# Kernel tuning notes

Hardware: AMD Instinct MI355X
Metric: run time of the kernel (lower is better)

The kernel has to match this reference:

```python
import math
import jax, jax.numpy as jnp
from jax import lax
import numpy as np

D_MODEL = 1024
BATCH = 16
SEQ = 2048
DEPTH = 1

MEM_LEN = 256

SSM_WIDTH = 512
SSM_GROUP = 16
SSM_GROUPS = SSM_WIDTH // SSM_GROUP
SSM_STATE = 64
SSM_DT_MIN = 1e-3
SSM_DT_MAX = 1e-1
SSM_EIG_CLIP = -1e-4

N_HEADS = 16
N_KV_HEADS = 4
HEAD_DIM = 64
GQA_GROUP = N_HEADS // N_KV_HEADS
CMP_BLOCK = 32
CMP_STRIDE = 16
CMP_HIDDEN = 256
SLC_BLOCK = 64
SLC_TOP_N = 8
WINDOW = 512
Q_BLOCK = 64
SEL_BIG = 1e9

X_HEADS = 4
X_HEAD_DIM = D_MODEL // X_HEADS

D_FF = 256 * ((8 * D_MODEL + 3 * 256 - 1) // (3 * 256))

DEEPNORM_ALPHA = (2.0 * DEPTH) ** 0.25
DEEPNORM_BETA = (8.0 * DEPTH) ** -0.25
LN_EPS = 1e-5

Q_WIDTH = N_HEADS * HEAD_DIM
KV_WIDTH = 2 * N_KV_HEADS * HEAD_DIM
IN_SPLITS = (SSM_WIDTH, Q_WIDTH, KV_WIDTH, KV_WIDTH, KV_WIDTH, 3 * N_HEADS, 2 * D_MODEL)
IN_WIDTH = sum(IN_SPLITS)


def _layer_norm(x, g, b):
    xf = x.astype(jnp.float32)
    mu = jnp.mean(xf, axis=-1, keepdims=True)
    var = jnp.mean(jnp.square(xf - mu), axis=-1, keepdims=True)
    return ((xf - mu) * lax.rsqrt(var + LN_EPS) * g + b).astype(x.dtype)


def _masked_softmax(s, mask):
    s = jnp.where(mask, s, -jnp.inf)
    m = jnp.max(s, axis=-1, keepdims=True)
    m = jnp.where(jnp.isfinite(m), m, 0.0)
    p = jnp.exp(s - m)
    return p / jnp.maximum(jnp.sum(p, axis=-1, keepdims=True), 1e-30)


def _alibi_slopes():
    h = jnp.arange(1, N_HEADS + 1, dtype=jnp.float32)
    return jnp.exp2(-8.0 * h / N_HEADS)


def _s5_branch(u, a_re, a_im, b_re, b_im, c_re, c_im, d_skip, log_dt, w_glu, b_glu, w_o):
    bsz, L, _ = u.shape
    uf = u.astype(jnp.float32)
    ug = uf.reshape(bsz, L, SSM_GROUPS, SSM_GROUP)
    lam_re = jnp.minimum(a_re.astype(jnp.float32), SSM_EIG_CLIP)
    lam_im = a_im.astype(jnp.float32)
    dt = jnp.exp(log_dt.astype(jnp.float32))[:, None]
    mag = jnp.exp(lam_re * dt)
    lb_re = mag * jnp.cos(lam_im * dt)
    lb_im = mag * jnp.sin(lam_im * dt)
    den = jnp.square(lam_re) + jnp.square(lam_im)
    nr = lb_re - 1.0
    f_re = (nr * lam_re + lb_im * lam_im) / den
    f_im = (lb_im * lam_re - nr * lam_im) / den
    br = b_re.astype(jnp.float32)
    bi = b_im.astype(jnp.float32)
    bb_re = f_re[..., None] * br - f_im[..., None] * bi
    bb_im = f_re[..., None] * bi + f_im[..., None] * br
    bu_re = jnp.einsum('blgc,gnc->blgn', ug, bb_re)
    bu_im = jnp.einsum('blgc,gnc->blgn', ug, bb_im)
    shape_a = (1, L, SSM_GROUPS, SSM_STATE)
    a_seq_re = jnp.broadcast_to(lb_re[None, None], shape_a)
    a_seq_im = jnp.broadcast_to(lb_im[None, None], shape_a)

    def combine(e1, e2):
        a1r, a1i, b1r, b1i = e1
        a2r, a2i, b2r, b2i = e2
        return (a1r * a2r - a1i * a2i,
                a1r * a2i + a1i * a2r,
                a2r * b1r - a2i * b1i + b2r,
                a2r * b1i + a2i * b1r + b2i)

    _, _, h_re, h_im = lax.associative_scan(combine, (a_seq_re, a_seq_im, bu_re, bu_im), axis=1)
    y = (jnp.einsum('blgn,gcn->blgc', h_re, c_re.astype(jnp.float32))
         - jnp.einsum('blgn,gcn->blgc', h_im, c_im.astype(jnp.float32)))
    y = y.reshape(bsz, L, SSM_WIDTH) + d_skip.astype(jnp.float32) * uf
    g = jax.nn.gelu(y)
    y = g * jax.nn.sigmoid(g @ w_glu.astype(jnp.float32) + b_glu.astype(jnp.float32))
    return y.astype(u.dtype) @ w_o


def _nsa_branch(q, kv_cmp, kv_slc, kv_win, gate_logits, cmp_pos, cmp_w1, cmp_b1, cmp_w2, w_o):
    bsz, L = q.shape[0], q.shape[1]
    n_cmp = L // CMP_STRIDE - CMP_BLOCK // CMP_STRIDE + 1
    n_slc = L // SLC_BLOCK
    n_sel = min(SLC_TOP_N, n_slc)
    scale = HEAD_DIM ** -0.5
    slopes = _alibi_slopes().reshape(N_KV_HEADS, GQA_GROUP)

    kv = jnp.moveaxis(kv_cmp, 2, 0)
    chunks = kv.reshape(2, bsz, L // CMP_STRIDE, CMP_STRIDE, N_KV_HEADS, HEAD_DIM)
    blocks = jnp.concatenate([chunks[:, :, r:r + n_cmp] for r in range(CMP_BLOCK // CMP_STRIDE)], axis=3)
    blocks = blocks + cmp_pos[:, None, None, :, None, :]
    flat = jnp.moveaxis(blocks, 3, 4).reshape(2, bsz, n_cmp, N_KV_HEADS, CMP_BLOCK * HEAD_DIM)
    hid = jax.nn.gelu(jnp.einsum('zbnhf,zfe->zbnhe', flat, cmp_w1) + cmp_b1[:, None, None, None, :])
    comp = jnp.einsum('zbnhe,zed->zbnhd', hid, cmp_w2)
    k_c, v_c = comp[0], comp[1]
    cmp_start = jnp.arange(n_cmp) * CMP_STRIDE
    cmp_end = cmp_start + CMP_BLOCK - 1
    slc_start = jnp.arange(n_slc) * SLC_BLOCK
    overlap = ((cmp_start[:, None] < slc_start[None, :] + SLC_BLOCK)
               & (cmp_end[:, None] >= slc_start[None, :])).astype(jnp.float32)

    k_s = kv_slc[:, :, 0].reshape(bsz, n_slc, SLC_BLOCK, N_KV_HEADS, HEAD_DIM).transpose(0, 3, 1, 2, 4)
    v_s = kv_slc[:, :, 1].reshape(bsz, n_slc, SLC_BLOCK, N_KV_HEADS, HEAD_DIM).transpose(0, 3, 1, 2, 4)

    pad = ((0, 0), (WINDOW, 0), (0, 0), (0, 0))
    k_w = jnp.pad(kv_win[:, :, 0], pad)
    v_w = jnp.pad(kv_win[:, :, 1], pad)

    qg = q.reshape(bsz, L, N_KV_HEADS, GQA_GROUP, HEAD_DIM)
    b_idx = jnp.arange(bsz)[:, None, None, None]
    h_idx = jnp.arange(N_KV_HEADS)[None, :, None, None]
    blk = jnp.arange(n_slc)
    in_blk = jnp.arange(SLC_BLOCK)
    win_off = jnp.arange(WINDOW + Q_BLOCK) - WINDOW

    def query_block(c):
        t0 = c * Q_BLOCK
        t = t0 + jnp.arange(Q_BLOCK)
        qc = lax.dynamic_slice_in_dim(qg, t0, Q_BLOCK, axis=1)

        s = jnp.einsum('bqhgd,bnhd->bhgqn', qc, k_c, preferred_element_type=jnp.float32) * scale
        dist = t[:, None] - cmp_end[None, :]
        s = s - slopes[:, :, None, None] * dist
        p_cmp = _masked_softmax(s, dist >= 0)
        o_cmp = jnp.einsum('bhgqn,bnhd->bqhgd', p_cmp, v_c)

        imp = jnp.einsum('bhgqn,nj->bhqj', p_cmp, overlap)
        cur = t // SLC_BLOCK
        forced = (blk[None, :] == 0) | (blk[None, :] == cur[:, None]) | (blk[None, :] == cur[:, None] - 1)
        future = blk[None, :] * SLC_BLOCK > t[:, None]
        imp = jnp.where(forced, SEL_BIG, jnp.where(future, -SEL_BIG, imp))
        _, idx = lax.top_k(imp, n_sel)
        k_sel = k_s[b_idx, h_idx, idx].reshape(bsz, N_KV_HEADS, Q_BLOCK, n_sel * SLC_BLOCK, HEAD_DIM)
        v_sel = v_s[b_idx, h_idx, idx].reshape(bsz, N_KV_HEADS, Q_BLOCK, n_sel * SLC_BLOCK, HEAD_DIM)
        s_pos = (idx[..., None] * SLC_BLOCK + in_blk).reshape(bsz, N_KV_HEADS, Q_BLOCK, n_sel * SLC_BLOCK)
        dist = t[:, None] - s_pos
        s = jnp.einsum('bqhgd,bhqsd->bhgqs', qc, k_sel, preferred_element_type=jnp.float32) * scale
        s = s - slopes[:, :, None, None] * dist[:, :, None]
        p = _masked_softmax(s, (dist >= 0)[:, :, None])
        o_slc = jnp.einsum('bhgqs,bhqsd->bqhgd', p, v_sel)

        k_wc = lax.dynamic_slice_in_dim(k_w, t0, WINDOW + Q_BLOCK, axis=1)
        v_wc = lax.dynamic_slice_in_dim(v_w, t0, WINDOW + Q_BLOCK, axis=1)
        w_pos = t0 + win_off
        dist = t[:, None] - w_pos[None, :]
        mask = (dist >= 0) & (dist < WINDOW) & (w_pos[None, :] >= 0)
        s = jnp.einsum('bqhgd,bkhd->bhgqk', qc, k_wc, preferred_element_type=jnp.float32) * scale
        s = s - slopes[:, :, None, None] * dist
        p = _masked_softmax(s, mask)
        o_win = jnp.einsum('bhgqk,bkhd->bqhgd', p, v_wc)
        return jnp.stack([o_cmp, o_slc, o_win], axis=0).astype(q.dtype)

    o = lax.map(query_block, jnp.arange(L // Q_BLOCK))
    o = jnp.moveaxis(o, 0, 2).reshape(3, bsz, L, N_HEADS, HEAD_DIM)
    g = jax.nn.sigmoid(gate_logits.astype(jnp.float32)).reshape(bsz, L, N_HEADS, 3)
    o = jnp.einsum('zblhd,blhz->blhd', o, g)
    return o.reshape(bsz, L, Q_WIDTH).astype(q.dtype) @ w_o


def _memory_cross_attention(h, mem, w_q, w_kv, w_o):
    bsz, L, _ = h.shape
    m = mem.shape[1]
    q = (h @ w_q).reshape(bsz, L, X_HEADS, X_HEAD_DIM)
    kv = (mem @ w_kv).reshape(bsz, m, 2, X_HEADS, X_HEAD_DIM)
    s = jnp.einsum('blhd,bmhd->bhlm', q, kv[:, :, 0], preferred_element_type=jnp.float32) * (X_HEAD_DIM ** -0.5)
    p = jax.nn.softmax(s, axis=-1)
    o = jnp.einsum('bhlm,bmhd->blhd', p, kv[:, :, 1]).astype(h.dtype)
    return o.reshape(bsz, L, D_MODEL) @ w_o


def _swiglu(h, w_in, w_out):
    gate, up = jnp.split(h @ w_in, 2, axis=-1)
    return (jax.nn.silu(gate) * up) @ w_out


def setup_inputs(seed: int = 0) -> dict:
    key = jax.random.key(seed)
    keys = iter(jax.random.split(key, 40))

    def nrm(shape, std):
        return std * jax.random.normal(next(keys), shape, jnp.float32)

    G, N = SSM_GROUPS, SSM_STATE
    n_idx = jnp.arange(N, dtype=jnp.float32)
    return {
        "x": nrm((BATCH, SEQ, D_MODEL), 1.0),
        "mem": nrm((BATCH, MEM_LEN, D_MODEL), 1.0),
        "ln_emb_g": 1.0 + nrm((D_MODEL,), 0.02),
        "ln_emb_b": nrm((D_MODEL,), 0.02),
        "w_in": nrm((DEPTH, D_MODEL, IN_WIDTH), D_MODEL ** -0.5),
        "ssm_a_re": -0.5 + nrm((DEPTH, G, N), 0.01),
        "ssm_a_im": jnp.pi * n_idx + nrm((DEPTH, G, N), 0.01),
        "ssm_b_re": nrm((DEPTH, G, N, SSM_GROUP), (2.0 * SSM_GROUP) ** -0.5),
        "ssm_b_im": nrm((DEPTH, G, N, SSM_GROUP), (2.0 * SSM_GROUP) ** -0.5),
        "ssm_c_re": nrm((DEPTH, G, SSM_GROUP, N), (2.0 * N) ** -0.5),
        "ssm_c_im": nrm((DEPTH, G, SSM_GROUP, N), (2.0 * N) ** -0.5),
        "ssm_d": nrm((DEPTH, SSM_WIDTH), 1.0),
        "ssm_log_dt": jax.random.uniform(next(keys), (DEPTH, G), jnp.float32,
                                         minval=math.log(SSM_DT_MIN), maxval=math.log(SSM_DT_MAX)),
# ... rest of the reference not shown
```

## Files before the change

kernel.hip:

```cpp
#include <hip/hip_runtime.h>
#include <hip/hip_cooperative_groups.h>
#include <cstdio>
#include <cstdint>
namespace cg = cooperative_groups;

typedef unsigned short bf16_t;
typedef short bf16x8 __attribute__((ext_vector_type(8)));
typedef float f32x4 __attribute__((ext_vector_type(4)));
typedef unsigned u32x4 __attribute__((ext_vector_type(4)));
typedef unsigned u32x2 __attribute__((ext_vector_type(2)));
#define DEV __device__ __forceinline__

constexpr int T_ = 32768, L_ = 2048;
constexpr float LOG2E = 1.4426950408889634f;
constexpr float ALPHA = 1.189207115002721f;
constexpr float LN_EPS = 1e-5f;
constexpr float NEG = -1e30f;
constexpr int LDS_BYTES = 147456;
constexpr int NTHR = 512, NWAVE = 8;
constexpr size_t MiB = 1048576;

constexpr size_t O_WIN_T = 0;
constexpr size_t O_WGLU_T = O_WIN_T + 5376ull * 1024 * 2;
constexpr size_t O_WSOUT_T = O_WGLU_T + 512ull * 512 * 2;
constexpr size_t O_W1_T = O_WSOUT_T + 1024ull * 512 * 2;
constexpr size_t O_W2_T = O_W1_T + 2ull * 256 * 2048 * 2;
constexpr size_t O_WNOUT_T = O_W2_T + 2ull * 256 * 256 * 2;
constexpr size_t O_WOUT_T = O_WNOUT_T + 2 * MiB;
constexpr size_t O_WXQ_T = O_WOUT_T + 2 * MiB;
constexpr size_t O_WXKV_T = O_WXQ_T + 2 * MiB;
constexpr size_t O_WXO_T = O_WXKV_T + 4 * MiB;
constexpr size_t O_WFIN_T = O_WXO_T + 2 * MiB;
constexpr size_t O_WFOUT_T = O_WFIN_T + 5632ull * 1024 * 2;
constexpr size_t O_BT1 = O_WFOUT_T + 1024ull * 2816 * 2;
constexpr size_t O_MTW = O_BT1 + 8 * MiB;
constexpr size_t O_KC = O_MTW + 20 * MiB;
constexpr size_t O_VCT = O_KC + 1 * MiB;
constexpr size_t O_GN = O_VCT + 1 * MiB;
constexpr size_t O_ST0 = O_GN + 6 * MiB;
constexpr size_t O_ST1 = O_ST0 + 262144;
constexpr size_t O_ST2 = O_ST1 + 262144;
constexpr size_t O_BIAS2 = O_ST2 + 262144;
constexpr size_t O_BPART = O_BIAS2 + 4096;
constexpr size_t O_BAR = O_BPART + 32768;
constexpr size_t O_A = 81 * MiB;
constexpr size_t O_KVC = O_A;
constexpr size_t O_KS = O_A + 32 * MiB;
constexpr size_t O_VST = O_A + 48 * MiB;
constexpr size_t O_KW = O_A + 64 * MiB;
constexpr size_t O_VWT = O_A + 80 * MiB;
constexpr size_t O_GB = O_A + 96 * MiB;
constexpr size_t O_MIXIN = O_A;
constexpr size_t O_MEMB = O_A + 64 * MiB;
constexpr size_t O_XK = O_A + 72 * MiB;
constexpr size_t O_XVT = O_A + 80 * MiB;
constexpr size_t O_V2 = O_A;
constexpr size_t O_B = O_A + 128 * MiB;
constexpr size_t O_SS = O_B;
constexpr size_t O_HID = O_B + 16 * MiB;
constexpr size_t O_Y = O_B + 64 * MiB;
constexpr size_t O_GM = O_Y;
constexpr size_t O_V1 = O_Y;
constexpr size_t O_X = O_Y + 128 * MiB;
constexpr size_t O_QB = O_X;
constexpr size_t O_UH = O_X + 64 * MiB;
constexpr size_t O_YS = O_X + 64 * MiB;
constexpr size_t O_FB = O_Y;
constexpr size_t WS_NEED = O_X + 104 * MiB;
static_assert(O_BAR + 16384 <= O_A, "F region overflow");

struct P {
    const float* in[33];
    float* out;
    unsigned char* ws;
    int ph_lo, ph_hi, coop, pad;
};

DEV int get_tid() { int t = threadIdx.x; asm volatile("" : "+v"(t)); return t; }
DEV int get_bid() { int t = blockIdx.x; asm volatile("" : "+s"(t)); return t; }
typedef __bf16 bf2_t __attribute__((ext_vector_type(2)));
typedef float f32x2_t __attribute__((ext_vector_type(2)));
DEV unsigned cvt_pk_bf16(float lo, float hi) { const f32x2_t f = {lo, hi}; const bf2_t r = __builtin_convertvector(f, bf2_t); return __builtin_bit_cast(unsigned, r); }
DEV bf16_t f2bf(float v) { return (bf16_t)(cvt_pk_bf16(v, 0.f) & 0xffffu); }
DEV float bf2f(unsigned v) { return __uint_as_float(v << 16); }
DEV float bflo(unsigned w) { return __uint_as_float(w << 16); }
DEV float bfhi(unsigned w) { return __uint_as_float(w & 0xffff0000u); }
DEV float fexp2(float x) { return __builtin_amdgcn_exp2f(x); }
DEV float frcp(float x) { return __builtin_amdgcn_rcpf(x); }
DEV float sigmoidf_(float x) { return frcp(1.f + fexp2(-x * LOG2E)); }
DEV float gelu_tanh(float x) { const float u = 0.7978845608028654f * (x + 0.044715f * x * x * x); return x * frcp(1.f + fexp2(-2.f * LOG2E * u)); }
DEV void st_bf4(bf16_t* p, float a, float b, float c, float d) { u32x2 w; w.x = cvt_pk_bf16(a, b); w.y = cvt_pk_bf16(c, d); *(u32x2*)p = w; }
DEV f32x4 ld_bf4(const bf16_t* p) { const u32x2 w = *(const u32x2*)p; return (f32x4){bflo(w.x), bfhi(w.x), bflo(w.y), bfhi(w.y)}; }
DEV float wred_sum(float v) {
#pragma unroll
    for (int o = 32; o >= 1; o >>= 1) v += __shfl_xor(v, o);
    return v;
}

DEV void ln_pass(const float* src, const float* g, const float* b, bf16_t* dstb, float* stats, float* dstf) {
    const int lane = get_tid() & 63, wid = get_tid() >> 6;
    const int nw = gridDim.x * NWAVE;
    for (int row = get_bid() * NWAVE + wid; row < T_; row += nw) {
        const f32x4* p = (const f32x4*)(src + (size_t)row * 1024);
        f32x4 v[4];
#pragma unroll
        for (int i = 0; i < 4; ++i) v[i] = p[lane + 64 * i];
        float s = 0.f;
#pragma unroll
        for (int i = 0; i < 4; ++i) s += (v[i][0] + v[i][1]) + (v[i][2] + v[i][3]);
        s = wred_sum(s);
        const float mu = s * (1.f / 1024.f);
        float q = 0.f;
#pragma unroll
        for (int i = 0; i < 4; ++i) { const f32x4 d = v[i] - mu; q += (d[0] * d[0] + d[1] * d[1]) + (d[2] * d[2] + d[3] * d[3]); }
        q = wred_sum(q);
        const float rstd = 1.0f / sqrtf(q * (1.f / 1024.f) + LN_EPS);
        if (stats && lane == 0) { stats[row * 2] = mu; stats[row * 2 + 1] = rstd; }
#pragma unroll
        for (int i = 0; i < 4; ++i) {
            const int col = (lane + 64 * i) * 4;
            const f32x4 gg = *(const f32x4*)(g + col), bb = *(const f32x4*)(b + col);
            const f32x4 y = (v[i] - mu) * rstd * gg + bb;
            if (dstb) st_bf4(dstb + (size_t)row * 1024 + col, y[0], y[1], y[2], y[3]);
            if (dstf) *(f32x4*)(dstf + (size_t)row * 1024 + col) = y;
        }
    }
}

DEV int colmap(int mode, int n) {
    if (mode == 0) return n;
    if (mode == 1) return n < 3072 ? n : (n < 5120 ? n + 48 : (n < 5168 ? n - 5120 + 3072 : -1));
    if (mode == 2) { const int blk = n >> 5, r = n & 31; return r < 16 ? blk * 16 + r : 2816 + blk * 16 + (r - 16); }
    return n < 64 ? n : -1;
}
DEV void conv_job(const float* src, int ldsrc, int K, int N, bf16_t* dst, int mode, unsigned char* lds, int& cursor) {
    const int tid = get_tid(), lane = tid & 63, gw = get_bid() * NWAVE + (tid >> 6), nw = gridDim.x * NWAVE;
    const int kb = K / 32, nitem = (N / 64) * kb;
    for (int t = (gw + nw - (cursor % nw)) % nw; t < nitem; t += nw) {
        const int k0 = (t % kb) * 32, n = (t / kb) * 64 + lane;
        const int sc = colmap(mode, n);
        float e[32];
#pragma unroll
        for (int r = 0; r < 32; ++r) e[r] = sc >= 0 ? src[(size_t)(k0 + r) * ldsrc + sc] : 0.f;
#pragma unroll
        for (int q = 0; q < 4; ++q) { u32x4 w; w.x = cvt_pk_bf16(e[8 * q], e[8 * q + 1]); w.y = cvt_pk_bf16(e[8 * q + 2], e[8 * q + 3]); w.z = cvt_pk_bf16(e[8 * q + 4], e[8 * q + 5]); w.w = cvt_pk_bf16(e[8 * q + 6], e[8 * q + 7]);
            *(u32x4*)(dst + (size_t)n * K + k0 + 8 * q) = w; }
    }
    cursor += nitem;
}

struct SsmIn { const float *a_re, *a_im, *b_re, *b_im, *c_re, *c_im, *log_dt; };
DEV void lb_pow(const SsmIn& s, int g, int n, float p, float& re, float& im) {
    const float lre = fminf(s.a_re[g * 64 + n], -1e-4f), lim = s.a_im[g * 64 + n], dt = expf(s.log_dt[g]);
    const float mag = expf(lre * dt * p); float sn, cs; sincosf(lim * dt * p, &sn, &cs);
    re = mag * cs; im = mag * sn;
}
DEV void bbar(const SsmIn& s, int g, int n, int c, float& re, float& im) {
    const float lre = fminf(s.a_re[g * 64 + n], -1e-4f), lim = s.a_im[g * 64 + n], dt = expf(s.log_dt[g]);
    const float mag = expf(lre * dt); float sn, cs; sincosf(lim * dt, &sn, &cs);
    const float sh = sinf(0.5f * lim * dt);
    const float nr = expm1f(lre * dt) - mag * 2.f * sh * sh, lbi = mag * sn;
    const float den = lre * lre + lim * lim;
    const float fre = (nr * lre + lbi * lim) / den, fim = (lbi * lre - nr * lim) / den;
    const float br = s.b_re[(g * 64 + n) * 16 + c], bi = s.b_im[(g * 64 + n) * 16 + c];
    re = fre * br - fim * bi; im = fre * bi + fim * br;
}
DEV void ssm_prep(const SsmIn& s, bf16_t* BT1, bf16_t* MTW, unsigned char* lds) {
    const int tid = get_tid();
    float* pw = (float*)lds;
    float* bb = pw + 33 * 128;
    float* cc = bb + 2048;
    float* fn = cc + 2048;
    float* km = fn + 128;
    for (int job = get_bid(); job < 512; job += gridDim.x) {
        const int g = job >> 4, pt = job & 15;
        __syncthreads();
        for (int e = tid; e < 33 * 64; e += NTHR) { float pr, pi; lb_pow(s, g, e & 63, (float)(e >> 6), pr, pi); pw[e * 2] = pr; pw[e * 2 + 1] = pi; }
        if (tid < 64) {
            const int n = tid;
            const float lre = fminf(s.a_re[g * 64 + n], -1e-4f), lim = s.a_im[g * 64 + n], dt = expf(s.log_dt[g]);
            const float mag = expf(lre * dt); float sn, cs; sincosf(lim * dt, &sn, &cs);
            const float sh = sinf(0.5f * lim * dt);
            const float nr = expm1f(lre * dt) - mag * 2.f * sh * sh, lbi = mag * sn;
            const float den = lre * lre + lim * lim;
            fn[n * 2] = (nr * lre + lbi * lim) / den; fn[n * 2 + 1] = (lbi * lre - nr * lim) / den;
        }
        for (int e = tid; e < 1024; e += NTHR) { const int c = e >> 6, n = e & 63; cc[e * 2] = s.c_re[(g * 16 + c) * 64 + n]; cc[e * 2 + 1] = s.c_im[(g * 16 + c) * 64 + n]; }
        __syncthreads();
        for (int e = tid; e < 1024; e += NTHR) { const int n = e >> 4; const float fre = fn[n * 2], fim = fn[n * 2 + 1];
            const float br = s.b_re[(g * 64) * 16 + e], bi = s.b_im[(g * 64) * 16 + e];
            bb[e * 2] = fre * br - fim * bi; bb[e * 2 + 1] = fre * bi + fim * br; }
        __syncthreads();
        for (int i = tid; i < 4096; i += NTHR) { const int e = pt * 4096 + i, nn = e >> 9, kk = e & 511, n = nn & 63, sidx = kk >> 4, c = kk & 15;
            const float pr = pw[((31 - sidx) * 64 + n) * 2], pi = pw[((31 - sidx) * 64 + n) * 2 + 1], br = bb[(n * 16 + c) * 2], bi = bb[(n * 16 + c) * 2 + 1];
            BT1[(size_t)g * 131072 + e] = f2bf((nn >> 6) ? (pr * bi + pi * br) : (pr * br - pi * bi)); }
        for (int i = tid; i < 4096; i += NTHR) BT1[(size_t)g * 131072 + 65536 + pt * 4096 + i] = 0;
        for (int i = tid; i < 4096; i += NTHR) { const int e = pt * 4096 + i, nn = e & 127, r = e >> 7, n = nn & 63, tau = r >> 4, c = r & 15;
            const float pr = pw[((tau + 1) * 64 + n) * 2], pi = pw[((tau + 1) * 64 + n) * 2 + 1], cr = cc[(c * 64 + n) * 2], ci = cc[(c * 64 + n) * 2 + 1];
            MTW[((size_t)g * 512 + r) * 640 + 512 + nn] = f2bf((nn >> 6) ? -(cr * pi + ci * pr) : (cr * pr - ci * pi)); }
        for (int i = tid; i < 32 * 512; i += NTHR) { const int r = pt * 32 + (i >> 9), kk = i & 511; if ((kk >> 4) > (r >> 4)) MTW[((size_t)g * 512 + r) * 640 + kk] = 0; }
        if (tid < 256) for (int dd = 0; dd < 2; ++dd) { const int d = 2 * pt + dd, c = tid >> 4, c2 = tid & 15; float acc = 0.f;
            for (int n = 0; n < 64; ++n) { const float cr = cc[(c * 64 + n) * 2], ci = cc[(c * 64 + n) * 2 + 1], pr = pw[(d * 64 + n) * 2], pi = pw[(d * 64 + n) * 2 + 1];
                const float xr = cr * pr - ci * pi, xi = cr * pi + ci * pr; acc += xr * bb[(n * 16 + c2) * 2] - xi * bb[(n * 16 + c2) * 2 + 1]; }
            km[dd * 256 + tid] = acc; }
        __syncthreads();
        if (tid < 256) for (int dd = 0; dd < 2; ++dd) { const int d = 2 * pt + dd; const bf16_t v = f2bf(km[dd * 256 + tid]); const int c = tid >> 4, c2 = tid & 15;
            for (int sidx = 0; sidx + d < 32; ++sidx) MTW[((size_t)g * 512 + (sidx + d) * 16 + c) * 640 + sidx * 16 + c2] = v; }
    }
    __syncthreads();
}
DEV void ssm_scan(const SsmIn& s, const float* SS, bf16_t* UH) {
    for (int idx = get_bid() * NTHR + get_tid(); idx < 32768; idx += gridDim.x * NTHR) {
        const int n = idx & 63, b = (idx >> 6) & 15, g = idx >> 10;
        float ar, ai; lb_pow(s, g, n, 32.f, ar, ai);
        float hr = 0.f, hi = 0.f;
        const size_t row0 = (size_t)(g * 16 + b) * 64;
#pragma unroll 8
        for (int k = 0; k < 64; ++k) {
            UH[(row0 + k) * 640 + 512 + n] = f2bf(hr); UH[(row0 + k) * 640 + 576 + n] = f2bf(hi);
            const float sr = SS[(row0 + k) * 128 + n], si = SS[(row0 + k) * 128 + 64 + n];
            const float nr = ar * hr - ai * hi + sr, ni = ar * hi + ai * hr + si;
            hr = nr; hi = ni;
        }
    }
}

struct GemmP { const bf16_t* A; const bf16_t* Bt; int lda, ldb, MT, NT, KT, nbatch; };
#define GLAS __attribute__((address_space(3)))
template <int WM, class Addr, class Epi>
DEV void gemm_run(const GemmP p, const Addr ad, const Epi epi, unsigned char* lds_) {
    constexpr int TM = 32 * WM, ABYTES = TM * 64, STAGE = ABYTES + 16384, NST = 4, NLA = WM / 4, NL = NLA + 2;
    GLAS unsigned char* lds = (GLAS unsigned char*)lds_;
    const int tid = get_tid(), lane = tid & 63, wid = __builtin_amdgcn_readfirstlane(tid >> 6), wr = wid >> 2, wc = wid & 3, l15 = lane & 15, quad = lane >> 4;
    int nx, x, jx, stride;
    { volatile GLAS unsigned* cw = (volatile GLAS unsigned*)(lds + LDS_BYTES - 16);
      const int nloc = (int)cw[0], nxc = (int)cw[1], rank = (int)cw[2], xcc = (int)cw[3];
      if (nloc > 0 && xcc < nxc && rank < nloc) { nx = nxc; x = xcc; jx = rank; stride = nloc; }
      else { nx = 1; x = 0; jx = get_bid(); stride = gridDim.x; } }
    nx = __builtin_amdgcn_readfirstlane(nx); x = __builtin_amdgcn_readfirstlane(x); jx = __builtin_amdgcn_readfirstlane(jx); stride = __builtin_amdgcn_readfirstlane(stride);
    const int MTT = p.MT / (WM / 4), NTT = p.NT / 2;
    const int SRtot = (p.nbatch * MTT) / 8, per = 8 * NTT, KT = p.KT * 2;
    int offA[NLA], offB[2];
#pragma unroll
    for (int i = 0; i < NLA; ++i) { const int slot = (wid + 8 * i) * 64 + lane, row = slot >> 2, c = (slot & 3) ^ ((row >> 2) & 3); offA[i] = row * p.lda + c * 8; }
#pragma unroll
    for (int i = 0; i < 2; ++i) { const int slot = (wid + 8 * i) * 64 + lane, row = slot >> 2, c = (slot & 3) ^ ((row >> 2) & 3); offB[i] = row * p.ldb + c * 8; }
    const int swz = ((quad ^ (l15 >> 2)) & 3) * 16;
    const int aoff = (wr * (WM * 16) + l15) * 64 + swz, boff = ABYTES + (wc * 64 + l15) * 64 + swz;
    int ls = jx, lkt = 0; const bf16_t* lA = nullptr; const bf16_t* lB = nullptr; bool lvalid;
#define GEMM_DECODE_L() do { const int q_ = ls / per, rem_ = ls % per, sr_ = x + nx * q_; lvalid = sr_ < SRtot; if (lvalid) { const int R_ = sr_ * 8 + (rem_ & 7), b_ = R_ / MTT; \
        lA = p.A + ad.a_off(b_) + (size_t)((R_ % MTT) * TM) * p.lda; lB = p.Bt + ad.b_off(b_) + (size_t)((rem_ >> 3) * 256) * p.ldb; } } while (0)
#define GEMM_ISSUE(stg) do { _Pragma("unroll") for (int i_ = 0; i_ < NLA; ++i_) \
        __builtin_amdgcn_global_load_lds((const unsigned*)(lA + offA[i_] + lkt * 32), (GLAS unsigned*)(lds + (stg) * STAGE + (wid + 8 * i_) * 1024), 16, 0, 0); \
        _Pragma("unroll") for (int i_ = 0; i_ < 2; ++i_) \
        __builtin_amdgcn_global_load_lds((const unsigned*)(lB + offB[i_] + lkt * 32), (GLAS unsigned*)(lds + (stg) * STAGE + ABYTES + (wid + 8 * i_) * 1024), 16, 0, 0); \
        ++issued; if (++lkt == KT) { lkt = 0; ls += stride; GEMM_DECODE_L(); } } while (0)
    GEMM_DECODE_L();
    int issued = 0;
    asm volatile("s_waitcnt vmcnt(0)" ::: "memory");
    __syncthreads();
#pragma unroll 1
    for (int t = 0; t < NST - 1; ++t) if (lvalid) GEMM_ISSUE(t);
    f32x4 acc[WM][4];
#pragma unroll
    for (int i = 0; i < WM; ++i)
#pragma unroll
        for (int j = 0; j < 4; ++j) acc[i][j] = (f32x4){0.f, 0.f, 0.f, 0.f};
    int cs = jx, ckt = 0, cst = 0; bool drain = false;
#pragma unroll 1
    for (int it = 0; it < issued; ++it) {
        const int y = issued - it - 1;
        if (drain || y == 0) asm volatile("s_waitcnt vmcnt(0)" ::: "memory");
        else if (WM == 8) { if (y == 1) asm volatile("s_waitcnt vmcnt(4)" ::: "memory"); else asm volatile("s_waitcnt vmcnt(8)" ::: "memory"); }
        else { if (y == 1) asm volatile("s_waitcnt vmcnt(3)" ::: "memory"); else asm volatile("s_waitcnt vmcnt(6)" ::: "memory"); }
        drain = false;
        __builtin_amdgcn_s_barrier();
        asm volatile("" ::: "memory");
        { const int nst = cst == 0 ? NST - 1 : cst - 1;
          if (lvalid) GEMM_ISSUE(nst); }
        asm volatile("" ::: "memory");
        const GLAS unsigned char* st = lds + cst * STAGE;
        cst = cst + 1 == NST ? 0 : cst + 1;
        bf16x8 af[WM], bfr[4];
#pragma unroll
        for (int i = 0; i < 4; ++i) bfr[i] = *(const GLAS bf16x8*)(st + boff + i * 1024);
#pragma unroll
        for (int i = 0; i < WM; ++i) af[i] = *(const GLAS bf16x8*)(st + aoff + i * 1024);
#pragma unroll
        for (int mi = 0; mi < WM; ++mi)
#pragma unroll
            for (int ni = 0; ni < 4; ++ni) acc[mi][ni] = __builtin_amdgcn_mfma_f32_16x16x32_bf16(bfr[ni], af[mi], acc[mi][ni], 0, 0, 0);
        if (++ckt == KT) {
            const int q_ = cs / per, rem_ = cs % per, R_ = (x + nx * q_) * 8 + (rem_ & 7);
#pragma unroll
            for (int h = 0; h < WM / 4; ++h)
                epi(reinterpret_cast<const f32x4 (&)[4][4]>(acc[4 * h]), R_ / MTT, (R_ % MTT) * TM + wr * (WM * 16) + h * 64, (rem_ >> 3) * 256 + wc * 64, l15, quad);
#pragma unroll
            for (int i = 0; i < WM; ++i)
#pragma unroll
                for (int j = 0; j < 4; ++j) acc[i][j] = (f32x4){0.f, 0.f, 0.f, 0.f};
            ckt = 0; cs += stride; drain = true;
        }
    }
    asm volatile("s_waitcnt vmcnt(0) lgkmcnt(0)" ::: "memory");
    __syncthreads();
#undef GEMM_DECODE_L
#undef GEMM_ISSUE
}
struct AddrNone { DEV size_t a_off(int) const { return 0; } DEV size_t b_off(int) const { return 0; } };
struct AddrStride { size_t as, bs; DEV size_t a_off(int b) const { return as * b; } DEV size_t b_off(int b) const { return bs * b; } };
struct AddrCmp1 { DEV size_t a_off(int b) const { return (size_t)b * 2048 * 64; } DEV size_t b_off(int b) const { return (size_t)((b >> 2) & 1) * 256 * 2048; } };
struct AddrCmp2 { DEV size_t a_off(int b) const { return (size_t)b * 128 * 256; } DEV size_t b_off(int b) const { return (size_t)((b >> 2) & 1) * 256 * 256; } };

#define EPI_ARGS const f32x4 (&acc)[4][4], int batch, int m0, int n0, int l15, int quad
struct EpiIn {
    bf16_t *UH, *Qb, *KVC, *KS, *VST, *KW, *VWT, *GM; float* GN;
    DEV void operator()(EPI_ARGS) const {
#pragma unroll
        for (int mi = 0; mi < 4; ++mi) {
            const int t = m0 + mi * 16 + l15, b = t >> 11, tt = t & 2047;
#pragma unroll
            for (int ni = 0; ni < 4; ++ni) {
                const f32x4 v = acc[mi][ni];
                const int c = n0 + ni * 16 + quad * 4;
                if (n0 < 512) {
                    const int g = c >> 4;
                    st_bf4(UH + ((size_t)((g * 16 + b) * 64 + (tt >> 5))) * 640 + (tt & 31) * 16 + (c & 15), v[0], v[1], v[2], v[3]);
                } else if (n0 < 1536) {
                    const float sc = 0.125f * LOG2E;
                    st_bf4(Qb + (size_t)t * 1024 + (c - 512), v[0] * sc, v[1] * sc, v[2] * sc, v[3] * sc);
                } else if (n0 < 2048) {
                    const int cc = c - 1536, z = cc >> 8, h = (cc >> 6) & 3, d = cc & 63;
                    st_bf4(KVC + ((size_t)(((b * 2 + z) * 4 + h) * 2048 + tt)) * 64 + d, v[0], v[1], v[2], v[3]);
                } else if (n0 < 3072) {
                    const int cc = (c - 2048) & 511, isw = (c - 2048) >> 9, h = (cc >> 6) & 3, d = cc & 63;
                    if (cc < 256) st_bf4((isw ? KW : KS) + ((size_t)((b * 4 + h) * 2048 + tt)) * 64 + d, v[0], v[1], v[2], v[3]);
                    else { bf16_t* o = (isw ? VWT : VST) + ((size_t)((b * 4 + h) * 64 + d)) * 2048 + tt;
#pragma unroll
                        for (int i = 0; i < 4; ++i) o[(size_t)i * 2048] = f2bf(v[i]); }
                } else if (n0 < 5120) {
                    st_bf4(GM + (size_t)t * 2048 + (c - 3072), sigmoidf_(v[0]), sigmoidf_(v[1]), sigmoidf_(v[2]), sigmoidf_(v[3]));
                } else {
                    const int cc = c - 5120;
                    if (cc < 48) *(f32x4*)(GN + (size_t)t * 48 + cc) = (f32x4){sigmoidf_(v[0]), sigmoidf_(v[1]), sigmoidf_(v[2]), sigmoidf_(v[3])};
                }
            }
        }
    }
};
struct EpiXkv {
    bf16_t *XK, *XVT;
    DEV void operator()(EPI_ARGS) const {
#pragma unroll
        for (int mi = 0; mi < 4; ++mi) {
            const int r = m0 + mi * 16 + l15, b = r >> 8, m = r & 255;
#pragma unroll
            for (int ni = 0; ni < 4; ++ni) {
                const f32x4 v = acc[mi][ni]; const int c = n0 + ni * 16 + quad * 4;
                if (n0 < 1024) st_bf4(XK + (size_t)r * 1024 + c, v[0], v[1], v[2], v[3]);
                else { const int cc = c - 1024, h = cc >> 8, d = cc & 255; bf16_t* o = XVT + ((size_t)((b * 4 + h) * 256 + d)) * 256 + m;
#pragma unroll
                    for (int i = 0; i < 4; ++i) o[i * 256] = f2bf(v[i]); }
            }
        }
    }
};
struct EpiSsmA { float* SS;
    DEV void operator()(EPI_ARGS) const {
        if (n0 >= 128) return;
#pragma unroll
        for (int mi = 0; mi < 4; ++mi)
#pragma unroll
            for (int ni = 0; ni < 4; ++ni) *(f32x4*)(SS + ((size_t)batch * 1024 + m0 + mi * 16 + l15) * 128 + n0 + ni * 16 + quad * 4) = acc[mi][ni];
    }
};
struct EpiCmp1 { bf16_t* HID; const float* bias2;
    DEV void operator()(EPI_ARGS) const {
        const int z = (batch >> 2) & 1;
#pragma unroll
        for (int ni = 0; ni < 4; ++ni) {
            const int c = n0 + ni * 16 + quad * 4; const f32x4 bv = *(const f32x4*)(bias2 + z * 256 + c);
#pragma unroll
            for (int mi = 0; mi < 4; ++mi) { const f32x4 v = acc[mi][ni] + bv;
                st_bf4(HID + ((size_t)batch * 128 + m0 + mi * 16 + l15) * 256 + c, gelu_tanh(v[0]), gelu_tanh(v[1]), gelu_tanh(v[2]), gelu_tanh(v[3])); }
        }
    }
};
struct EpiCmp2 { bf16_t *KC, *VCT;
    DEV void operator()(EPI_ARGS) const {
        if (n0 >= 64) return;
        const int z = (batch >> 2) & 1, bh = (batch >> 3) * 4 + (batch & 3);
#pragma unroll
        for (int mi = 0; mi < 4; ++mi) { const int r = m0 + mi * 16 + l15;
#pragma unroll
            for (int ni = 0; ni < 4; ++ni) { const f32x4 v = acc[mi][ni]; const int c = n0 + ni * 16 + quad * 4;
                if (z == 0) st_bf4(KC + ((size_t)bh * 128 + r) * 64 + c, v[0], v[1], v[2], v[3]);
                else {
#pragma unroll
                    for (int i = 0; i < 4; ++i) VCT[((size_t)bh * 64 + c + i) * 128 + r] = f2bf(v[i]); } } }
    }
};
struct EpiSsmB { const bf16_t* UH; const float* dskip; bf16_t* GB;
    DEV void operator()(EPI_ARGS) const {
#pragma unroll
        for (int mi = 0; mi < 4; ++mi) { const int r = m0 + mi * 16 + l15, b = r >> 6, k = r & 63;
#pragma unroll
            for (int ni = 0; ni < 4; ++ni) { const int col = n0 + ni * 16 + quad * 4, tau = col >> 4, c = col & 15;
                const f32x4 u = ld_bf4(UH + ((size_t)batch * 1024 + r) * 640 + col);
                const f32x4 dv = *(const f32x4*)(dskip + batch * 16 + c);
                const f32x4 y = acc[mi][ni] + dv * u;
                st_bf4(GB + ((size_t)(b * 2048 + k * 32 + tau)) * 512 + batch * 16 + c, gelu_tanh(y[0]), gelu_tanh(y[1]), gelu_tanh(y[2]), gelu_tanh(y[3])); } }
    }
};
struct EpiGlu { const bf16_t* GB; const float* bglu; bf16_t* YS;
    DEV void operator()(EPI_ARGS) const {
#pragma unroll
        for (int ni = 0; ni < 4; ++ni) { const int c = n0 + ni * 16 + quad * 4; const f32x4 bv = *(const f32x4*)(bglu + c);
#pragma unroll
            for (int mi = 0; mi < 4; ++mi) { const size_t o = (size_t)(m0 + mi * 16 + l15) * 512 + c; const f32x4 g = ld_bf4(GB + o); const f32x4 v = acc[mi][ni] + bv;
                st_bf4(YS + o, g[0] * sigmoidf_(v[0]), g[1] * sigmoidf_(v[1]), g[2] * sigmoidf_(v[2]), g[3] * sigmoidf_(v[3])); } }
    }
};
struct EpiSout { const bf16_t* GM; bf16_t* P1;
    DEV void operator()(EPI_ARGS) const {
#pragma unroll
        for (int mi = 0; mi < 4; ++mi) { const size_t t = m0 + mi * 16 + l15;
#pragma unroll
            for (int ni = 0; ni < 4; ++ni) { const int c = n0 + ni * 16 + quad * 4; const f32x4 g = ld_bf4(GM + t * 2048 + c); const f32x4 v = acc[mi][ni] * g;
                st_bf4(P1 + t * 1024 + c, v[0], v[1], v[2], v[3]); } }
    }
};
struct EpiNout { const bf16_t* GM; const bf16_t* P1; bf16_t* MIX;
    DEV void operator()(EPI_ARGS) const {
#pragma unroll
        for (int mi = 0; mi < 4; ++mi) { const size_t t = m0 + mi * 16 + l15;
#pragma unroll
            for (int ni = 0; ni < 4; ++ni) { const int c = n0 + ni * 16 + quad * 4; const f32x4 g = ld_bf4(GM + t * 2048 + 1024 + c); const f32x4 v = acc[mi][ni] * g + ld_bf4(P1 + t * 1024 + c);
                st_bf4(MIX + t * 1024 + c, v[0], v[1], v[2], v[3]); } }
    }
};
struct EpiRes { const float* src; const float* stats; const float* g; const float* b; float* dst;
    DEV void operator()(EPI_ARGS) const {
#pragma unroll
        for (int mi = 0; mi < 4; ++mi) { const size_t t = m0 + mi * 16 + l15; const float mu = stats[t * 2], rs = stats[t * 2 + 1];
#pragma unroll
            for (int ni = 0; ni < 4; ++ni) { const int c = n0 + ni * 16 + quad * 4;
                const f32x4 xv = *(const f32x4*)(src + t * 1024 + c), gg = *(const f32x4*)(g + c), bb = *(const f32x4*)(b + c);
                *(f32x4*)(dst + t * 1024 + c) = ((xv - mu) * rs * gg + bb) * ALPHA + acc[mi][ni]; } }
    }
};
struct EpiScaleBf { bf16_t* O; int ldc; float sc;
    DEV void operator()(EPI_ARGS) const {
#pragma unroll
        for (int mi = 0; mi < 4; ++mi)
#pragma unroll
            for (int ni = 0; ni < 4; ++ni) { const f32x4 v = acc[mi][ni] * sc; st_bf4(O + (size_t)(m0 + mi * 16 + l15) * ldc + n0 + ni * 16 + quad * 4, v[0], v[1], v[2], v[3]); }
    }
};
struct EpiFfnIn { bf16_t* FB;
    DEV void operator()(EPI_ARGS) const {
#pragma unroll
        for (int mi = 0; mi < 4; ++mi) { const size_t t = m0 + mi * 16 + l15;
#pragma unroll
            for (int pp = 0; pp < 2; ++pp) { const f32x4 ga = acc[mi][2 * pp], up = acc[mi][2 * pp + 1]; const int j = (n0 + pp * 32) / 2 + quad * 4;
                st_bf4(FB + t * 2816 + j, ga[0] * sigmoidf_(ga[0]) * up[0], ga[1] * sigmoidf_(ga[1]) * up[1], ga[2] * sigmoidf_(ga[2]) * up[2], ga[3] * sigmoidf_(ga[3]) * up[3]); } }
    }
};

DEV float qmax(float v) { auto a = __builtin_amdgcn_permlane16_swap(__float_as_uint(v), __float_as_uint(v), false, false); v = fmaxf(__uint_as_float(a[0]), __uint_as_float(a[1]));
    auto b = __builtin_amdgcn_permlane32_swap(__float_as_uint(v), __float_as_uint(v), false, false); return fmaxf(__uint_as_float(b[0]), __uint_as_float(b[1])); }
DEV float qsum(float v) { auto a = __builtin_amdgcn_permlane16_swap(__float_as_uint(v), __float_as_uint(v), false, false); v = __uint_as_float(a[0]) + __uint_as_float(a[1]);
    auto b = __builtin_amdgcn_permlane32_swap(__float_as_uint(v), __float_as_uint(v), false, false); return __uint_as_float(b[0]) + __uint_as_float(b[1]); }
DEV bf16x8 pack_p(const f32x4& a, const f32x4& b) { u32x4 w; w.x = cvt_pk_bf16(a[0], a[1]); w.y = cvt_pk_bf16(a[2], a[3]); w.z = cvt_pk_bf16(b[0], b[1]); w.w = cvt_pk_bf16(b[2], b[3]); return __builtin_bit_cast(bf16x8, w); }
DEV void st_vt(unsigned char* rowbase, int e, const u32x4& v) {
    const int grp = e >> 2, ep = e & 3, a = ep >> 1, qp = (ep & 1) * 2;
    unsigned char* o = rowbase + grp * 64 + (qp * 8 + a * 4) * 2;
    *(u32x2*)o = (u32x2){v.x, v.y}; *(u32x2*)(o + 16) = (u32x2){v.z, v.w};
}

struct NsaCtx { const bf16_t *Qb, *KC, *VCT, *KS, *VST, *KW, *VWT; const float* GN; bf16_t* ON; };
constexpr float MINIT = -1e20f;

template <int MODE, bool BOUND>
DEV void nsa_tile(const unsigned char* Kl, const unsigned char* Vl, const bf16x8 (&Qf)[2][2], f32x4 (&O)[2][4], float (&m)[2], float (&l)[2],
                  const float (&slope)[2], int dist0, bool sel, int l15, int quad) {
    const float d0f = (float)dist0;
#pragma unroll
    for (int g = 0; g < 2; ++g) {
        f32x4 S[4];
#pragma unroll
        for (int kt = 0; kt < 4; ++kt) { S[kt] = (f32x4){0.f, 0.f, 0.f, 0.f};
#pragma unroll
            for (int ks = 0; ks < 2; ++ks) { const bf16x8 kf = *(const bf16x8*)(Kl + (kt * 16 + l15) * 144 + ks * 64 + quad * 16); S[kt] = __builtin_amdgcn_mfma_f32_16x16x32_bf16(kf, Qf[g][ks], S[kt], 0, 0, 0); } }
        float base = -slope[g] * d0f;
        if (MODE == 0) base = sel ? base : NEG;
        typedef float f2 __attribute__((ext_vector_type(2)));
        const f2 sl_lo = {0.f, slope[g]}, sl_hi = {2.f * slope[g], 3.f * slope[g]};
        float tmax = NEG;
        f2 Slo[4], Shi[4];
#pragma unroll
        for (int kt = 0; kt < 4; ++kt) {
            const float bk = fmaf(slope[g], (float)(16 * kt), base);
            f2 lo = (f2){S[kt][0], S[kt][1]} + (sl_lo + bk), hi = (f2){S[kt][2], S[kt][3]} + (sl_hi + bk);
            if (BOUND) {
#pragma unroll
                for (int i = 0; i < 4; ++i) { const int cc = 16 * kt + i; bool v = cc <= dist0; if (MODE == 1) v = v && (cc > dist0 - 512);
                    if (i < 2) lo[i] = v ? lo[i] : NEG; else hi[i - 2] = v ? hi[i - 2] : NEG; }
            }
            Slo[kt] = lo; Shi[kt] = hi;
            tmax = fmaxf(fmaxf(tmax, lo[0]), lo[1]); tmax = fmaxf(fmaxf(tmax, hi[0]), hi[1]);
        }
        tmax = qmax(tmax);
        const float mnew = fmaxf(m[g], tmax), alpha = fexp2(m[g] - mnew);
        f2 rs2 = {0.f, 0.f};
#pragma unroll
        for (int kt = 0; kt < 4; ++kt) {
            const f2 a = Slo[kt] - mnew, b = Shi[kt] - mnew;
            const f2 pa = {fexp2(a[0]), fexp2(a[1])}, pb = {fexp2(b[0]), fexp2(b[1])};
            rs2 += pa; rs2 += pb;
            S[kt] = (f32x4){pa[0], pa[1], pb[0], pb[1]};
        }
        l[g] = l[g] * alpha + (rs2[0] + rs2[1]); m[g] = mnew;
        const bf16x8 P0 = pack_p(S[0], S[1]), P1 = pack_p(S[2], S[3]);
#pragma unroll
        for (int dt = 0; dt < 4; ++dt) { O[g][dt] = O[g][dt] * alpha;
            const bf16x8 v0 = *(const bf16x8*)(Vl + (dt * 16 + l15) * 144 + quad * 16), v1 = *(const bf16x8*)(Vl + (dt * 16 + l15) * 144 + 64 + quad * 16);
            O[g][dt] = __builtin_amdgcn_mfma_f32_16x16x32_bf16(v0, P0, O[g][dt], 0, 0, 0);
            O[g][dt] = __builtin_amdgcn_mfma_f32_16x16x32_bf16(v1, P1, O[g][dt], 0, 0, 0); }
    }
}

template <int MODE>
DEV void nsa_tiles(unsigned char* lds, const bf16_t* Kg, const bf16_t* VTg, unsigned tilemask, unsigned wmask, unsigned qmask, int jb0, int jb1,
                   const bf16x8 (&Qf)[2][2], f32x4 (&O)[2][4], float (&m)[2], float (&l)[2], const float (&slope)[2], int tq, int l15, int quad) {
    const int tid = get_tid();
    const int prow = tid >> 3, pe = tid & 7;
    unsigned rem = tilemask;
    int j = __builtin_ctz(rem); rem &= rem - 1;
    u32x4 rk, rv;
    rk = *(const u32x4*)(Kg + (size_t)(64 * j + prow) * 64 + pe * 8); rv = *(const u32x4*)(VTg + (size_t)prow * 2048 + 64 * j + pe * 8);
    int cur = 0;
    *(u32x4*)(lds + prow * 144 + pe * 16) = rk; st_vt(lds + 9216 + prow * 144, pe, rv);
    __syncthreads();
    for (;;) {
        int jn = -1;
        if (rem) { jn = __builtin_ctz(rem); rem &= rem - 1;
            rk = *(const u32x4*)(Kg + (size_t)(64 * jn + prow) * 64 + pe * 8); rv = *(const u32x4*)(VTg + (size_t)prow * 2048 + 64 * jn + pe * 8); }
        __builtin_amdgcn_sched_barrier(0);
        const unsigned char* st = lds + cur * 18432;
        if (MODE == 1 || ((wmask >> j) & 1u)) {
            const int dist0 = tq - 64 * j - 4 * quad; const bool sel = (qmask >> j) & 1u;
            if (j == jb0 || j == jb1) nsa_tile<MODE, true>(st, st + 9216, Qf, O, m, l, slope, dist0, sel, l15, quad);
            else nsa_tile<MODE, false>(st, st + 9216, Qf, O, m, l, slope, dist0, sel, l15, quad);
        }
        if (jn >= 0) { unsigned char* sn = lds + (cur ^ 1) * 18432; *(u32x4*)(sn + prow * 144 + pe * 16) = rk; st_vt(sn + 9216 + prow * 144, pe, rv); }
        __syncthreads();
        if (jn < 0) break;
        j = jn; cur ^= 1;
    }
}

DEV void nsa_unit(const NsaCtx& c, int b, int hkv, int qb, unsigned char* lds) {
    const int tid = get_tid(), lane = tid & 63, wid = tid >> 6, l15 = lane & 15, quad = lane >> 4;
    const int qs = wid & 3, hp = wid >> 2;
    const int tq = qb * 64 + qs * 16 + l15, cur = qb;
    const size_t trow = (size_t)b * 2048 + tq;
    const int head0 = hkv * 4 + hp * 2;
    const float* gnp = c.GN + trow * 48 + head0 * 3;
    unsigned char* stash = lds + 36864 + wid * 4096;
    float* xch = (float*)(lds + 69632);
    unsigned* smask = (unsigned*)(lds + 102400);
    const int bh = b * 4 + hkv;
    {
        const bf16_t* Kg = c.KC + (size_t)bh * 128 * 64; const bf16_t* Vg = c.VCT + (size_t)bh * 64 * 128;
#pragma unroll
        for (int i = 0; i < 2; ++i) { const int pc = tid + 512 * i;
            *(u32x4*)(lds + (pc >> 3) * 144 + (pc & 7) * 16) = *(const u32x4*)(Kg + pc * 8);
            st_vt(lds + 18432 + (pc >> 4) * 272, pc & 15, *(const u32x4*)(Vg + pc * 8)); }
    }
    __syncthreads();
    const int nkt = (4 * qb + 2) / 16 + 1;
    float Mx[8], Sm[8];
#pragma unroll
    for (int kt = 0; kt < 8; ++kt) { Mx[kt] = NEG; Sm[kt] = 0.f; }
#ifdef NSA_NO_CMP
    for (int g = 0; g < 0; ++g) {
#else
#pragma unroll 1
    for (int g = 0; g < 2; ++g) {
#endif
        bf16x8 Qg[2];
#pragma unroll
        for (int ks = 0; ks < 2; ++ks) Qg[ks] = *(const bf16x8*)(c.Qb + trow * 1024 + (head0 + g) * 64 + ks * 32 + quad * 8);
        const float slope_g = exp2f(-0.5f * (float)(head0 + g + 1)) * LOG2E;
        f32x4 S[8];
#pragma unroll
        for (int kt = 0; kt < 8; ++kt) { S[kt] = (f32x4){0.f, 0.f, 0.f, 0.f};
            if (kt < nkt) {
#pragma unroll
                for (int ks = 0; ks < 2; ++ks) { const bf16x8 kf = *(const bf16x8*)(lds + (kt * 16 + l15) * 144 + ks * 64 + quad * 16); S[kt] = __builtin_amdgcn_mfma_f32_16x16x32_bf16(kf, Qg[ks], S[kt], 0, 0, 0); } } }
        float mx = NEG;
        const int d0 = tq - 31 - 64 * quad; const float base = -slope_g * (float)d0;
#pragma unroll
        for (int kt = 0; kt < 8; ++kt)
// ... 372 lines not shown
```

Baseline: 2.865 ms.

## Switch GEMM to double-buffered 64-wide K tiles with 8-chunk swizzle

The shared GEMM routine moves from a 4-stage pipeline with 32-element K slices to a 2-stage double buffer with 64-element K slices. Each stage now holds twice the A and B data, and the LDS swizzle and fragment offsets are reworked to fit 128-byte rows. The aim is fewer barriers and loop iterations per K, with more MFMAs per synchronisation. In exchange, every iteration waits for vmcnt(0), so load latency is hidden behind only one stage of compute.

```diff
diff --git a/kernel.hip b/kernel.hip
--- a/kernel.hip
+++ b/kernel.hip
@@ -229,7 +229,7 @@
 #define GLAS __attribute__((address_space(3)))
 template <int WM, class Addr, class Epi>
 DEV void gemm_run(const GemmP p, const Addr ad, const Epi epi, unsigned char* lds_) {
-    constexpr int TM = 32 * WM, ABYTES = TM * 64, STAGE = ABYTES + 16384, NST = 4, NLA = WM / 4, NL = NLA + 2;
+    constexpr int TM = 32 * WM, ABYTES = TM * 128, STAGE = ABYTES + 32768, NLA = WM / 2;
     GLAS unsigned char* lds = (GLAS unsigned char*)lds_;
     const int tid = get_tid(), lane = tid & 63, wid = __builtin_amdgcn_readfirstlane(tid >> 6), wr = wid >> 2, wc = wid & 3, l15 = lane & 15, quad = lane >> 4;
     int nx, x, jx, stride;
@@ -239,57 +239,55 @@
       else { nx = 1; x = 0; jx = get_bid(); stride = gridDim.x; } }
     nx = __builtin_amdgcn_readfirstlane(nx); x = __builtin_amdgcn_readfirstlane(x); jx = __builtin_amdgcn_readfirstlane(jx); stride = __builtin_amdgcn_readfirstlane(stride);
     const int MTT = p.MT / (WM / 4), NTT = p.NT / 2;
-    const int SRtot = (p.nbatch * MTT) / 8, per = 8 * NTT, KT = p.KT * 2;
-    int offA[NLA], offB[2];
-#pragma unroll
-    for (int i = 0; i < NLA; ++i) { const int slot = (wid + 8 * i) * 64 + lane, row = slot >> 2, c = (slot & 3) ^ ((row >> 2) & 3); offA[i] = row * p.lda + c * 8; }
-#pragma unroll
-    for (int i = 0; i < 2; ++i) { const int slot = (wid + 8 * i) * 64 + lane, row = slot >> 2, c = (slot & 3) ^ ((row >> 2) & 3); offB[i] = row * p.ldb + c * 8; }
-    const int swz = ((quad ^ (l15 >> 2)) & 3) * 16;
-    const int aoff = (wr * (WM * 16) + l15) * 64 + swz, boff = ABYTES + (wc * 64 + l15) * 64 + swz;
+    const int SRtot = (p.nbatch * MTT) / 8, per = 8 * NTT, KT = p.KT;
+    int offA[NLA], offB[4];
+#pragma unroll
+    for (int i = 0; i < NLA; ++i) { const int row = (wid + 8 * i) * 8 + (lane >> 3), c = (lane & 7) ^ ((row >> 1) & 7); offA[i] = row * p.lda + c * 8; }
+#pragma unroll
+    for (int i = 0; i < 4; ++i) { const int row = (wid + 8 * i) * 8 + (lane >> 3), c = (lane & 7) ^ ((row >> 1) & 7); offB[i] = row * p.ldb + c * 8; }
+    const int sw = (l15 >> 1) & 7;
+    int aoff[2], boff[2];
+#pragma unroll
+    for (int ks = 0; ks < 2; ++ks) { const int c = ((ks * 4 + quad) ^ sw) * 16; aoff[ks] = (wr * (WM * 16) + l15) * 128 + c; boff[ks] = ABYTES + (wc * 64 + l15) * 128 + c; }
     int ls = jx, lkt = 0; const bf16_t* lA = nullptr; const bf16_t* lB = nullptr; bool lvalid;
 #define GEMM_DECODE_L() do { const int q_ = ls / per, rem_ = ls % per, sr_ = x + nx * q_; lvalid = sr_ < SRtot; if (lvalid) { const int R_ = sr_ * 8 + (rem_ & 7), b_ = R_ / MTT; \
         lA = p.A + ad.a_off(b_) + (size_t)((R_ % MTT) * TM) * p.lda; lB = p.Bt + ad.b_off(b_) + (size_t)((rem_ >> 3) * 256) * p.ldb; } } while (0)
 #define GEMM_ISSUE(stg) do { _Pragma("unroll") for (int i_ = 0; i_ < NLA; ++i_) \
-        __builtin_amdgcn_global_load_lds((const unsigned*)(lA + offA[i_] + lkt * 32), (GLAS unsigned*)(lds + (stg) * STAGE + (wid + 8 * i_) * 1024), 16, 0, 0); \
-        _Pragma("unroll") for (int i_ = 0; i_ < 2; ++i_) \
-        __builtin_amdgcn_global_load_lds((const unsigned*)(lB + offB[i_] + lkt * 32), (GLAS unsigned*)(lds + (stg) * STAGE + ABYTES + (wid + 8 * i_) * 1024), 16, 0, 0); \
+        __builtin_amdgcn_global_load_lds((const unsigned*)(lA + offA[i_] + lkt * 64), (GLAS unsigned*)(lds + (stg) * STAGE + (wid + 8 * i_) * 1024), 16, 0, 0); \
+        _Pragma("unroll") for (int i_ = 0; i_ < 4; ++i_) \
+        __builtin_amdgcn_global_load_lds((const unsigned*)(lB + offB[i_] + lkt * 64), (GLAS unsigned*)(lds + (stg) * STAGE + ABYTES + (wid + 8 * i_) * 1024), 16, 0, 0); \
         ++issued; if (++lkt == KT) { lkt = 0; ls += stride; GEMM_DECODE_L(); } } while (0)
     GEMM_DECODE_L();
     int issued = 0;
     asm volatile("s_waitcnt vmcnt(0)" ::: "memory");
     __syncthreads();
-#pragma unroll 1
-    for (int t = 0; t < NST - 1; ++t) if (lvalid) GEMM_ISSUE(t);
+    if (lvalid) GEMM_ISSUE(0);
     f32x4 acc[WM][4];
 #pragma unroll
     for (int i = 0; i < WM; ++i)
 #pragma unroll
         for (int j = 0; j < 4; ++j) acc[i][j] = (f32x4){0.f, 0.f, 0.f, 0.f};
-    int cs = jx, ckt = 0, cst = 0; bool drain = false;
+    int cs = jx, ckt = 0;
 #pragma unroll 1
     for (int it = 0; it < issued; ++it) {
-        const int y = issued - it - 1;
-        if (drain || y == 0) asm volatile("s_waitcnt vmcnt(0)" ::: "memory");
-        else if (WM == 8) { if (y == 1) asm volatile("s_waitcnt vmcnt(4)" ::: "memory"); else asm volatile("s_waitcnt vmcnt(8)" ::: "memory"); }
-        else { if (y == 1) asm volatile("s_waitcnt vmcnt(3)" ::: "memory"); else asm volatile("s_waitcnt vmcnt(6)" ::: "memory"); }
-        drain = false;
+        asm volatile("s_waitcnt vmcnt(0)" ::: "memory");
         __builtin_amdgcn_s_barrier();
         asm volatile("" ::: "memory");
-        { const int nst = cst == 0 ? NST - 1 : cst - 1;
-          if (lvalid) GEMM_ISSUE(nst); }
+        if (lvalid) GEMM_ISSUE((it + 1) & 1);
         asm volatile("" ::: "memory");
-        const GLAS unsigned char* st = lds + cst * STAGE;
-        cst = cst + 1 == NST ? 0 : cst + 1;
-        bf16x8 af[WM], bfr[4];
-#pragma unroll
-        for (int i = 0; i < 4; ++i) bfr[i] = *(const GLAS bf16x8*)(st + boff + i * 1024);
-#pragma unroll
-        for (int i = 0; i < WM; ++i) af[i] = *(const GLAS bf16x8*)(st + aoff + i * 1024);
-#pragma unroll
-        for (int mi = 0; mi < WM; ++mi)
-#pragma unroll
-            for (int ni = 0; ni < 4; ++ni) acc[mi][ni] = __builtin_amdgcn_mfma_f32_16x16x32_bf16(bfr[ni], af[mi], acc[mi][ni], 0, 0, 0);
+        const GLAS unsigned char* st = lds + (it & 1) * STAGE;
+#pragma unroll
+        for (int ks = 0; ks < 2; ++ks) {
+            bf16x8 af[WM], bfr[4];
+#pragma unroll
+            for (int i = 0; i < 4; ++i) bfr[i] = *(const GLAS bf16x8*)(st + boff[ks] + i * 2048);
+#pragma unroll
+            for (int i = 0; i < WM; ++i) af[i] = *(const GLAS bf16x8*)(st + aoff[ks] + i * 2048);
+#pragma unroll
+            for (int mi = 0; mi < WM; ++mi)
+#pragma unroll
+                for (int ni = 0; ni < 4; ++ni) acc[mi][ni] = __builtin_amdgcn_mfma_f32_16x16x32_bf16(bfr[ni], af[mi], acc[mi][ni], 0, 0, 0);
+        }
         if (++ckt == KT) {
             const int q_ = cs / per, rem_ = cs % per, R_ = (x + nx * q_) * 8 + (rem_ & 7);
 #pragma unroll
@@ -299,7 +297,7 @@
             for (int i = 0; i < WM; ++i)
 #pragma unroll
                 for (int j = 0; j < 4; ++j) acc[i][j] = (f32x4){0.f, 0.f, 0.f, 0.f};
-            ckt = 0; cs += stride; drain = true;
+            ckt = 0; cs += stride;
         }
     }
     asm volatile("s_waitcnt vmcnt(0) lgkmcnt(0)" ::: "memory");
```

Result: faster. 2.681 ms (-6.4%).
